# Kernel optimization log

Measured on AMD Instinct MI355X. Metric: run time of the kernel, lower is better.

Reference implementation:

```python
"""Hybrid bidirectional encoder block with parallel head groups (Hymba-style).

Each layer: RMSNorm -> ONE combined input projection whose columns are split between
  (A) a bidirectional gated linear attention group (GLA, chunked, low-rank data-dependent
      key-wise decay, separate decay parameters per direction, per-head RMS output norm)
  (B) a short gated convolution group  y = B * conv3(C * h)  (centred depthwise width-3)
Each group is multiplied by its own SiLU gate path (Mamba-block widening), the two group
outputs are concatenated over head groups and sent through ONE output projection, then a
plain residual add. A final RMSNorm closes the trunk.

Inputs:  x (BATCH, SEQ, D_MODEL) float32 plus per-layer parameters (leading DEPTH axis).
Output:  (BATCH, SEQ, D_MODEL)
"""
import jax, jax.numpy as jnp
from jax import lax
import numpy as np

D_MODEL = 1024
BATCH = 8
SEQ = 4096
DEPTH = 1

GLA_HEADS = 4
GLA_DK = 128
GLA_DV = 256
GLA_QK_W = GLA_HEADS * GLA_DK
GLA_V_W = GLA_HEADS * GLA_DV
GATE_RANK = 16
GATE_NORM = 16.0
CHUNK = 64
CONV_W = 1024
CONV_WIDTH = 3
MIX_W = GLA_V_W + CONV_W
SPLITS = [GLA_QK_W, GLA_QK_W, GLA_V_W, GLA_V_W, GATE_RANK, GATE_RANK,
          CONV_W, CONV_W, CONV_W, CONV_W]
IN_W = sum(SPLITS)
EPS = 1e-6


def rmsnorm(x, g):
    xf = x.astype(jnp.float32)
    y = xf * lax.rsqrt(jnp.mean(xf * xf, axis=-1, keepdims=True) + EPS)
    return (y * g.astype(jnp.float32)).astype(x.dtype)


def gla_direction(q, k, v, g, strict):
    """Chunked gated linear attention in one scan direction.
    q,k,g: (B,H,S,dk) float32, g = log decay (<=0); v: (B,H,S,dv).
    Output o_i = q_i^T S_i with S_i = sum_{j<=i (or j<i if strict)} diag(prod_{t=j+1..i} a_t) k_j v_j^T.
    """
    bsz, nh, s, dk = q.shape
    dv = v.shape[-1]
    n = s // CHUNK
    q = q.reshape(bsz, nh, n, CHUNK, dk)
    k = k.reshape(bsz, nh, n, CHUNK, dk)
    v = v.reshape(bsz, nh, n, CHUNK, dv)
    g = g.reshape(bsz, nh, n, CHUNK, dk)
    b = jnp.cumsum(g, axis=3)
    b_ref = b[:, :, :, CHUNK // 2:CHUNK // 2 + 1, :]
    att = jnp.einsum('bhncd,bhnjd->bhncj', q * jnp.exp(b - b_ref), k * jnp.exp(b_ref - b))
    mask = jnp.tril(jnp.ones((CHUNK, CHUNK), dtype=bool), k=-1 if strict else 0)
    att = jnp.where(mask, att, 0.0)
    o_intra = jnp.einsum('bhncj,bhnjv->bhncv', att, v)
    b_last = b[:, :, :, -1:, :]
    q_in = q * jnp.exp(b)
    k_out = k * jnp.exp(b_last - b)
    decay_chunk = jnp.exp(b_last[:, :, :, 0, :])
    xs = (jnp.moveaxis(q_in, 2, 0), jnp.moveaxis(k_out, 2, 0),
          jnp.moveaxis(v, 2, 0), jnp.moveaxis(decay_chunk, 2, 0))

    def step(state, inp):
        qc, kc, vc, dc = inp
        o = jnp.einsum('bhcd,bhdv->bhcv', qc, state)
        state = dc[..., None] * state + jnp.einsum('bhcd,bhcv->bhdv', kc, vc)
        return state, o

    s0 = jnp.zeros((bsz, nh, dk, dv), jnp.float32)
    _, o_inter = lax.scan(step, s0, xs)
    o = o_intra + jnp.moveaxis(o_inter, 0, 2)
    return o.reshape(bsz, nh, s, dv)


def to_heads(t, d):
    bsz, s, _ = t.shape
    return t.reshape(bsz, s, -1, d).transpose(0, 2, 1, 3)


def hybrid_mixer(h, w_in, w_gk_f, b_gk_f, w_gk_b, b_gk_b, gla_norm_g, conv_w, conv_b, w_out):
    bsz, s, _ = h.shape
    proj = jnp.einsum('bsd,de->bse', h, w_in)
    idx = np.cumsum(SPLITS)[:-1].tolist()
    (q, k, v, z_a, lr_f, lr_b, b_gate, c_gate, h_c, z_c) = jnp.split(proj, idx, axis=-1)
    f32 = jnp.float32
    q = to_heads(q.astype(f32), GLA_DK) * (GLA_DK ** -0.5)
    k = to_heads(k.astype(f32), GLA_DK)
    v = to_heads(v.astype(f32), GLA_DV)
    g_f = jax.nn.log_sigmoid(jnp.einsum('bsr,re->bse', lr_f.astype(f32), w_gk_f.astype(f32))
                             + b_gk_f.astype(f32)) / GATE_NORM
    g_b = jax.nn.log_sigmoid(jnp.einsum('bsr,re->bse', lr_b.astype(f32), w_gk_b.astype(f32))
                             + b_gk_b.astype(f32)) / GATE_NORM
    g_f = to_heads(g_f, GLA_DK)
    g_b = to_heads(g_b, GLA_DK)
    o_fwd = gla_direction(q, k, v, g_f, strict=False)
    flip = lambda t: jnp.flip(t, axis=2)
    o_bwd = flip(gla_direction(flip(q), flip(k), flip(v), flip(g_b), strict=True))
    o = o_fwd + o_bwd
    o = o * lax.rsqrt(jnp.mean(o * o, axis=-1, keepdims=True) + EPS) * gla_norm_g.astype(f32)
    y_a = o.transpose(0, 2, 1, 3).reshape(bsz, s, GLA_V_W)
    y_a = (y_a * jax.nn.silu(z_a.astype(f32))).astype(h.dtype)
    u = c_gate * h_c
    up = jnp.pad(u, ((0, 0), (1, 1), (0, 0)))
    conv = (conv_w[0] * up[:, :-2] + conv_w[1] * up[:, 1:-1] + conv_w[2] * up[:, 2:]) + conv_b
    y_c = b_gate * conv * jax.nn.silu(z_c)
    y = jnp.concatenate([y_a, y_c.astype(h.dtype)], axis=-1)
    return jnp.einsum('bse,ed->bsd', y, w_out)


def setup_inputs(seed: int = 0) -> dict:
    key = jax.random.key(seed)
    ks = jax.random.split(key, 14)
    nrm = lambda k_, shp, sc: jax.random.normal(k_, shp, jnp.float32) * sc
    return {
        "x": nrm(ks[0], (BATCH, SEQ, D_MODEL), 1.0),
        "norm_g": 1.0 + nrm(ks[1], (DEPTH, D_MODEL), 0.02),
        "w_in": nrm(ks[2], (DEPTH, D_MODEL, IN_W), D_MODEL ** -0.5),
        "w_gk_f": nrm(ks[3], (DEPTH, GATE_RANK, GLA_QK_W), GATE_RANK ** -0.5),
        "b_gk_f": nrm(ks[4], (DEPTH, GLA_QK_W), 0.1),
        "w_gk_b": nrm(ks[5], (DEPTH, GATE_RANK, GLA_QK_W), GATE_RANK ** -0.5),
        "b_gk_b": nrm(ks[6], (DEPTH, GLA_QK_W), 0.1),
        "gla_norm_g": 1.0 + nrm(ks[7], (DEPTH, GLA_DV), 0.02),
        "conv_w": nrm(ks[8], (DEPTH, CONV_WIDTH, CONV_W), CONV_WIDTH ** -0.5),
        "conv_b": nrm(ks[9], (DEPTH, CONV_W), 0.02),
        "w_out": nrm(ks[10], (DEPTH, MIX_W, D_MODEL), MIX_W ** -0.5),
        "final_g": 1.0 + nrm(ks[11], (D_MODEL,), 0.02),
    }


def reference(x, norm_g, w_in, w_gk_f, b_gk_f, w_gk_b, b_gk_b, gla_norm_g, conv_w, conv_b, w_out, final_g):
    for layer in range(DEPTH):
        h = rmsnorm(x, norm_g[layer])
        x = x + hybrid_mixer(h, w_in[layer], w_gk_f[layer], b_gk_f[layer], w_gk_b[layer],
                             b_gk_b[layer], gla_norm_g[layer], conv_w[layer], conv_b[layer],
                             w_out[layer])
    return rmsnorm(x, final_g)
```

## Files before the change

### kernel.hip

```cpp
#include <hip/hip_runtime.h>
#include <hip/hip_cooperative_groups.h>
#include <cstdio>
#include <cstdint>
namespace cg = cooperative_groups;
namespace pg8 {
#define PG8_LAS __attribute__((address_space(3)))
typedef unsigned short bf16_t;
typedef short bf16x8 __attribute__((ext_vector_type(8)));
typedef float f32x4 __attribute__((ext_vector_type(4)));
typedef unsigned u32x4 __attribute__((ext_vector_type(4)));
constexpr int BM = 256, BK = 64, HALF = 128, HTB = HALF * BK * 2  , STAGE_BYTES = 8 * HTB, NXCD = 8, WGM = 8;

__host__ __device__ __forceinline__ int lds_byte(int r, int c) { const int st = (r >> 4) * 2 + (c >> 5), rr = r & 15, cc = c & 31, ob = rr * 64 + cc * 2; return st * 1024 + (ob ^ (((ob >> 9) & 1) << 5)); }
__host__ __device__ __forceinline__ void stage_rc(int b, int& R, int& C) { const int st = b / 1024, sb = b % 1024, swz = sb ^ (((sb >> 9) & 1) << 5); R = (st >> 1) * 16 + swz / 64; C = (st & 1) * 32 + (swz % 64) / 2; }
__host__ __device__ __forceinline__ int perm32(int rho) { const int n = rho >> 4, i = rho & 15; return 8 * (i >> 2) + 4 * n + (i & 3); }

struct Unit { int pm, pn; };
struct Gemm { const bf16_t* A; const bf16_t* Bt; int M, N, K; };

struct StaticOrder {
    int nM, nN, nwg, G, c;
    __host__ __device__ void init(int M, int N, int G_, int c_) { nM = M / BM; nN = N / BM; nwg = nM * nN; G = G_; c = c_; }
    __host__ __device__ bool next(int i, Unit& u) const {
        const long L = (long)i * G + c; if (L >= nwg) return false;
// ... 303 lines not shown
#pragma unroll
    for (int i = 0; i < 8; ++i) { const size_t off = (tb + 8 * w + i) * 512 + col; qu[i] = *(const unsigned*)(c.Q + off); ku[i] = *(const unsigned*)(c.K + off); }
    { const int ni = next_item >= 0 ? next_item : item; const int n2 = (ni >> 2) & 63, b2 = ni >> 8; lrv = *(const f32x4*)(c.LR + ((size_t)b2 * SEQ + (size_t)n2 * CH) * 32 + tid * 4); }
    __syncthreads();
    LAS float* Zs = (LAS float*)(lds + 20480);
    { const int r16 = lane & 15, q = lane >> 4; const u32x4 z4 = {0u, 0u, 0u, 0u}; const f32x4 zero = {0.f, 0.f, 0.f, 0.f};
#pragma unroll
      for (int tt = 0; tt < 4; ++tt) { const LAS float* lr = lrs + (16 * tt + r16) * 32 + 8 * q; const f32x4 l0 = *(const LAS f32x4*)lr, l1 = *(const LAS f32x4*)(lr + 4);
          u32x4 bu; bu.x = pkbf(l0.x, l0.y); bu.y = pkbf(l0.z, l0.w); bu.z = pkbf(l1.x, l1.y); bu.w = pkbf(l1.z, l1.w);
          const u32x4 bfw = q < 2 ? bu : z4, bbw = q < 2 ? z4 : bu;
          const f32x4 zf = MFMA16(Aop, __builtin_bit_cast(bf16x8, bfw), zero), zb = MFMA16(Aop, __builtin_bit_cast(bf16x8, bbw), zero);
          *(LAS f32x4*)(Zs + (size_t)(16 * tt + r16) * 132 + 16 * w + 4 * q) = zf; *(LAS f32x4*)(Zs + (size_t)(64 + 16 * tt + r16) * 132 + 16 * w + 4 * q) = zb; } }
    __syncthreads();
    float g[2][8][2];
#pragma unroll
    for (int dir = 0; dir < 2; ++dir)
#pragma unroll
        for (int i = 0; i < 8; ++i) { const f32x2v z = *(const LAS f32x2v*)(Zs + (size_t)(dir * 64 + 8 * w + i) * 132 + d);
            g[dir][i][0] = logsig16(z.x + bgv[dir][0]); g[dir][i][1] = logsig16(z.y + bgv[dir][1]); }
#pragma unroll
    for (int dd = 0; dd < 2; ++dd) {
        float s = 0.f;
#pragma unroll
        for (int i = 0; i < 8; ++i) { s += g[0][i][dd]; g[0][i][dd] = s; }
        tots[(0 * 8 + w) * 128 + d + dd] = s;
        s = 0.f;
#pragma unroll
        for (int i = 7; i >= 0; --i) { s += g[1][i][dd]; g[1][i][dd] = s; }
        tots[(1 * 8 + w) * 128 + d + dd] = s;
    }
    if (w == 4) { gref[d] = g[0][0][0]; gref[d + 1] = g[0][0][1]; }
    if (w == 3) { gref[128 + d] = g[1][7][0]; gref[128 + d + 1] = g[1][7][1]; }
    __syncthreads();
    float pre[2][2], bref[2][2], ball[2][2];
#pragma unroll
    for (int dd = 0; dd < 2; ++dd) {
        float pf = 0.f, af = 0.f, rf = 0.f, pb = 0.f, ab = 0.f, rb = 0.f;
#pragma unroll
        for (int ww = 0; ww < 8; ++ww) { const float tf = tots[ww * 128 + d + dd], tbk = tots[(8 + ww) * 128 + d + dd];
            af += tf; ab += tbk; if (ww < w) pf += tf; if (ww > w) pb += tbk; if (ww < 4) rf += tf; if (ww > 3) rb += tbk; }
        pre[0][dd] = pf; pre[1][dd] = pb; ball[0][dd] = af; ball[1][dd] = ab;
        bref[0][dd] = rf + gref[d + dd]; bref[1][dd] = rb + gref[128 + d + dd];
    }
    if (w == 0) {
#pragma unroll
        for (int dir = 0; dir < 2; ++dir) { float* ev = c.EV + (size_t)((((b * 4 + h) * 2 + dir) * 64) + n) * 256;
            f32x2v e1; e1.x = __builtin_amdgcn_exp2f(bref[dir][0]); e1.y = __builtin_amdgcn_exp2f(bref[dir][1]);
            f32x2v e2; e2.x = __builtin_amdgcn_exp2f(ball[dir][0] - bref[dir][0]); e2.y = __builtin_amdgcn_exp2f(ball[dir][1] - bref[dir][1]);
            *(f32x2v*)(ev + d) = e1; *(f32x2v*)(ev + 128 + d) = e2; }
    }
    const size_t hb = ((size_t)(b * 4 + h) * SEQ + (size_t)n * CH) * 128 + d;
#pragma unroll
    for (int i = 0; i < 8; ++i) { const size_t off = hb + (size_t)(8 * w + i) * 128;
        const float q0 = bflo(qu[i]), q1 = bfhi(qu[i]), k0 = bflo(ku[i]), k1 = bfhi(ku[i]);
#pragma unroll
        for (int dir = 0; dir < 2; ++dir) {
            const float e0 = __builtin_amdgcn_exp2f(pre[dir][0] + g[dir][i][0] - bref[dir][0]), e1 = __builtin_amdgcn_exp2f(pre[dir][1] + g[dir][i][1] - bref[dir][1]);
            const float r0 = __builtin_amdgcn_rcpf(e0), r1 = __builtin_amdgcn_rcpf(e1);
            *(unsigned*)((dir ? c.QAB : c.QAF) + off) = pkbf(q0 * e0, q1 * e1);
            *(unsigned*)((dir ? c.KAB : c.KAF) + off) = pkbf(k0 * r0, k1 * r1); }
    }
}
__device__ __forceinline__ void unpack8(const u32x4 u, float (&f)[8]) { f[0] = bflo(u.x); f[1] = bfhi(u.x); f[2] = bflo(u.y); f[3] = bfhi(u.y); f[4] = bflo(u.z); f[5] = bfhi(u.z); f[6] = bflo(u.w); f[7] = bfhi(u.w); }
__device__ __forceinline__ void conv_item(const Ctx& c, int cb) {
    const int tid = threadIdx.x, ch = (tid & 127) * 8, tq = tid >> 7;
    float w0[8], w1[8], w2[8], bb[8];
#pragma unroll
    for (int e = 0; e < 8; ++e) { w0[e] = c.conv_w[ch + e]; w1[e] = c.conv_w[1024 + ch + e]; w2[e] = c.conv_w[2048 + ch + e]; bb[e] = c.conv_b[ch + e]; }
    const size_t t0 = (size_t)cb * 64 + 16 * tq; const int pos0 = (int)(t0 % SEQ);
    const u32x4 zero4 = {0u, 0u, 0u, 0u};
    float prev[8], cur[8];
    { u32x4 up = *(const u32x4*)(c.U + (pos0 > 0 ? t0 - 1 : t0) * 1024 + ch); if (pos0 == 0) up = zero4; unpack8(up, prev); }
    unpack8(*(const u32x4*)(c.U + t0 * 1024 + ch), cur);
#pragma unroll
    for (int hb = 0; hb < 2; ++hb) {
        u32x4 un[8], bzr[8];
#pragma unroll
        for (int i = 0; i < 8; ++i) { const size_t t = t0 + 8 * hb + i;
            { const bool inb = (pos0 + 8 * hb + i + 1 < SEQ); un[i] = *(const u32x4*)(c.U + (inb ? t + 1 : t) * 1024 + ch); if (!inb) un[i] = zero4; }
            bzr[i] = *(const u32x4*)(c.BZ + t * 1024 + ch); }
#pragma unroll
        for (int i = 0; i < 8; ++i) { const size_t t = t0 + 8 * hb + i; float nxt[8], bz[8], y[8];
            unpack8(un[i], nxt); unpack8(bzr[i], bz);
#pragma unroll
            for (int e = 0; e < 8; ++e) { y[e] = bz[e] * (w0[e] * prev[e] + w1[e] * cur[e] + w2[e] * nxt[e] + bb[e]); prev[e] = cur[e]; cur[e] = nxt[e]; }
            u32x4 o; o.x = pkbf(y[0], y[1]); o.y = pkbf(y[2], y[3]); o.z = pkbf(y[4], y[5]); o.w = pkbf(y[6], y[7]);
            *(u32x4*)(c.Y + t * 2048 + 1024 + ch) = o; }
    }
}
__device__ __forceinline__ void phase2(const Ctx& c, LAS unsigned char* lds) {
    {
        const int G4 = (int)gridDim.x >> 2, h = (int)blockIdx.x & 3; int p = (int)blockIdx.x >> 2;
        if ((int)blockIdx.x < 4 * G4) {
            const int col = h * 128 + 2 * (threadIdx.x & 63);
            float bgv[2][2];
#pragma unroll
            for (int dir = 0; dir < 2; ++dir) { const float* bg = dir ? c.bgb : c.bgf; const f32x2v bb = *(const f32x2v*)(bg + col); bgv[dir][0] = bb.x; bgv[dir][1] = bb.y; }
            bf16x8 Aop;
            { const int lane_ = threadIdx.x & 63, w_ = __builtin_amdgcn_readfirstlane(threadIdx.x >> 6), q_ = lane_ >> 4; const float* Wsrc = q_ < 2 ? c.wgf : c.wgb;
              const int dcol = h * 128 + 16 * w_ + (lane_ & 15), r0 = 8 * (q_ & 1); float t_[8];
#pragma unroll
              for (int j = 0; j < 8; ++j) t_[j] = Wsrc[(r0 + j) * 512 + dcol];
              u32x4 au; au.x = pkbf(t_[0], t_[1]); au.y = pkbf(t_[2], t_[3]); au.z = pkbf(t_[4], t_[5]); au.w = pkbf(t_[6], t_[7]); Aop = __builtin_bit_cast(bf16x8, au); }
            f32x4 lrv = (f32x4){0.f, 0.f, 0.f, 0.f};
            if (p < 512) { const int n0 = p & 63, b0 = p >> 6; lrv = *(const f32x4*)(c.LR + ((size_t)b0 * SEQ + (size_t)n0 * CH) * 32 + threadIdx.x * 4); }
            for (; p < 512; p += G4) { const int pn = p + G4; gla_pre_item(c, p * 4 + h, pn < 512 ? pn * 4 + h : -1, lrv, Aop, bgv, lds); }
        }
    }
}

constexpr int L_SET = 44032, L_QA = 0, L_KA = 17408, L_V = 34816, L_ATT = 88064  , L_XT = 106496, L_EV = 123904  , L_CV = 125952;
typedef short s16x4 __attribute__((ext_vector_type(4)));
typedef short v4i16_t __attribute__((ext_vector_type(4)));
__device__ __forceinline__ bf16x8 lds16(LAS unsigned char* p) { return *(const LAS bf16x8*)p; }
__device__ __forceinline__ bf16x8 lds_tr(LAS unsigned char* p0, int pitch4) {
    const s16x4 lo = __builtin_bit_cast(s16x4, __builtin_amdgcn_ds_read_tr16_b64_v4i16((LAS v4i16_t*)p0));
    const s16x4 hi = __builtin_bit_cast(s16x4, __builtin_amdgcn_ds_read_tr16_b64_v4i16((LAS v4i16_t*)(p0 + pitch4)));
    return __builtin_shufflevector(lo, hi, 0, 1, 2, 3, 4, 5, 6, 7);
}
#define LDS_BAR() do { asm volatile("s_waitcnt lgkmcnt(0)" ::: "memory"); __builtin_amdgcn_s_barrier(); asm volatile("" ::: "memory"); } while (0)
struct ScanStage { u32x4 q[2], k[2], v, ev, cu0, cu1, cu2, cbz; };
__device__ __forceinline__ void scan_item(const Ctx& c, int item, LAS unsigned char* lds) {
    const int dvs = item & 3, dir = (item >> 2) & 1, h = (item >> 3) & 3, b = item >> 5;
    const int tid = threadIdx.x, lane = tid & 63, w = __builtin_amdgcn_readfirstlane(tid >> 6), r = lane & 15, q = lane >> 4;
    const bf16_t* QA = (dir ? c.QAB : c.QAF) + (size_t)(b * 4 + h) * SEQ * 128;
    const bf16_t* KA = (dir ? c.KAB : c.KAF) + (size_t)(b * 4 + h) * SEQ * 128;
    const bf16_t* Vh = c.V + (size_t)((b * 4 + h) * 4 + dvs) * SEQ * 64;
    bf16_t* O = dir ? c.Y + (size_t)b * SEQ * 2048 + h * 256 + dvs * 64 : c.OF + (size_t)((b * 4 + h) * 4 + dvs) * SEQ * 64;
    const int opitch = dir ? 2048 : 64;
    const float* EV = c.EV + (size_t)(((b * 4 + h) * 2 + dir) * 64) * 256;
    f32x4 T[4];
#pragma unroll
    for (int i = 0; i < 4; ++i) T[i] = (f32x4){0.f, 0.f, 0.f, 0.f};
    ScanStage R0, R1;
    const int cch = (tid & 127) * 8; const size_t ctok0 = (size_t)item * 128 + (tid >> 7);
    f32x4 cw0[2], cw1[2], cw2[2], cwb[2];
#pragma unroll
    for (int e = 0; e < 2; ++e) { cw0[e] = *(const f32x4*)(c.conv_w + cch + 4 * e); cw1[e] = *(const f32x4*)(c.conv_w + 1024 + cch + 4 * e); cw2[e] = *(const f32x4*)(c.conv_w + 2048 + cch + 4 * e); cwb[e] = *(const f32x4*)(c.conv_b + cch + 4 * e); }
    u32x2* const dummy = (u32x2*)((unsigned char*)c.ssq + 480 * MiB) + (size_t)blockIdx.x * 512 + tid;
#define SCAN_LOAD(R, ss, CV) do { const int nn_ = dir ? 63 - (ss) : (ss); \
        (R).q[0] = *(const u32x4*)(QA + (size_t)nn_ * 8192 + tid * 8); (R).q[1] = *(const u32x4*)(QA + (size_t)nn_ * 8192 + 4096 + tid * 8); \
        (R).k[0] = *(const u32x4*)(KA + (size_t)nn_ * 8192 + tid * 8); (R).k[1] = *(const u32x4*)(KA + (size_t)nn_ * 8192 + 4096 + tid * 8); \
        (R).v = *(const u32x4*)(Vh + (size_t)nn_ * 4096 + tid * 8); \
        (R).ev = *(const u32x4*)(EV + (size_t)nn_ * 256 + (tid & 63) * 4); \
        if (CV) { const size_t t_ = ctok0 + 4 * (((ss) - 1) >> 1); const int p_ = (int)(t_ & (SEQ - 1)); \
          (R).cu0 = *(const u32x4*)(c.U + (p_ > 0 ? t_ - 1 : t_) * 1024 + cch); (R).cu1 = *(const u32x4*)(c.U + t_ * 1024 + cch); \
          (R).cu2 = *(const u32x4*)(c.U + (p_ + 1 < SEQ ? t_ + 1 : t_) * 1024 + cch); (R).cbz = *(const u32x4*)(c.BZ + t_ * 1024 + cch); } } while (0)
#define SCAN_PUT(R, set, CV) do { LAS unsigned char* sb_ = lds + (set) * L_SET; \
        *(LAS u32x4*)(sb_ + L_QA + (tid >> 4) * 272 + (tid & 15) * 16) = (R).q[0]; *(LAS u32x4*)(sb_ + L_QA + (32 + (tid >> 4)) * 272 + (tid & 15) * 16) = (R).q[1]; \
        *(LAS u32x4*)(sb_ + L_KA + (tid >> 4) * 272 + (tid & 15) * 16) = (R).k[0]; *(LAS u32x4*)(sb_ + L_KA + (32 + (tid >> 4)) * 272 + (tid & 15) * 16) = (R).k[1]; \
        *(LAS u32x4*)(sb_ + L_V + (tid >> 3) * 144 + (tid & 7) * 16) = (R).v; \
        *(LAS u32x4*)(lds + L_EV + (set) * 1024 + (tid & 63) * 16) = (R).ev;     \
        if (CV) { *(LAS u32x4*)(lds + L_CV + tid * 16) = (R).cu0; *(LAS u32x4*)(lds + L_CV + 8192 + tid * 16) = (R).cu1; *(LAS u32x4*)(lds + L_CV + 16384 + tid * 16) = (R).cu2; *(LAS u32x4*)(lds + L_CV + 24576 + tid * 16) = (R).cbz; } } while (0)
    const int jt = w & 3, tt0 = 2 * (w >> 2), vt = w & 3;
    const int rowoff272 = r * 272 + q * 16, rowoff144 = r * 144 + q * 16;
    const int troff272 = (8 * q + ((lane >> 2) & 3)) * 272 + (lane & 3) * 8, troff144 = (8 * q + ((lane >> 2) & 3)) * 144 + (lane & 3) * 8;
    f32x4 e2prev = (f32x4){1.f, 1.f, 1.f, 1.f};
#define SCAN_ATT(setx, abuf) do { LAS unsigned char* sx_ = lds + (setx) * L_SET; LAS unsigned char* ab_ = lds + L_ATT + (abuf) * 9216; \
        f32x4 c0 = (f32x4){0.f, 0.f, 0.f, 0.f}, c1 = c0; \
        _Pragma("unroll") for (int ks = 0; ks < 4; ++ks) { \
            const bf16x8 a = lds16(sx_ + L_KA + (16 * jt) * 272 + rowoff272 + ks * 64); \
            const bf16x8 b0 = lds16(sx_ + L_QA + (16 * tt0) * 272 + rowoff272 + ks * 64); \
            const bf16x8 b1 = lds16(sx_ + L_QA + (16 * (tt0 + 1)) * 272 + rowoff272 + ks * 64); \
            c0 = MFMA16(a, b0, c0); c1 = MFMA16(a, b1, c1); } \
        const int j0 = 16 * jt + 4 * q; \
        _Pragma("unroll") for (int half = 0; half < 2; ++half) { const int t = 16 * (tt0 + half) + r; const f32x4 cc = half ? c1 : c0; float v[4]; \
            _Pragma("unroll") for (int i = 0; i < 4; ++i) { const int j = j0 + i; const bool keep = dir ? (j > t) : (j <= t); v[i] = keep ? cc[i] : 0.f; } \
            u32x2 o; o.x = pkbf(v[0], v[1]); o.y = pkbf(v[2], v[3]); \
            *(LAS u32x2*)(ab_ + t * 144 + j0 * 2) = o; } } while (0)
#define SCAN_CONV(pi) do { const size_t ct_ = ctok0 + 4 * (pi); const int cpos_ = (int)(ct_ & (SEQ - 1)); \
        u32x4 cup_ = *(const LAS u32x4*)(lds + L_CV + tid * 16); const u32x4 cuc_ = *(const LAS u32x4*)(lds + L_CV + 8192 + tid * 16); \
        u32x4 cun_ = *(const LAS u32x4*)(lds + L_CV + 16384 + tid * 16); const u32x4 cbz_ = *(const LAS u32x4*)(lds + L_CV + 24576 + tid * 16); \
        if (cpos_ == 0) cup_ = (u32x4){0u, 0u, 0u, 0u}; if (cpos_ + 1 >= SEQ) cun_ = (u32x4){0u, 0u, 0u, 0u}; \
        float up_[8], uc_[8], un_[8], bz_[8]; unpack8(cup_, up_); unpack8(cuc_, uc_); unpack8(cun_, un_); unpack8(cbz_, bz_); \
        float y_[8]; \
        _Pragma("unroll") for (int e = 0; e < 8; ++e) y_[e] = bz_[e] * (cw0[e >> 2][e & 3] * up_[e] + cw1[e >> 2][e & 3] * uc_[e] + cw2[e >> 2][e & 3] * un_[e] + cwb[e >> 2][e & 3]); \
        u32x4 yo; yo.x = pkbf(y_[0], y_[1]); yo.y = pkbf(y_[2], y_[3]); yo.z = pkbf(y_[4], y_[5]); yo.w = pkbf(y_[6], y_[7]); \
        *(u32x4*)(c.Y + ct_ * 2048 + 1024 + cch) = yo; } while (0)
    SCAN_LOAD(R0, 0, 0); SCAN_PUT(R0, 0, 0);
    SCAN_LOAD(R0, 1, 1); SCAN_LOAD(R1, 2, 0);
    LDS_BAR();
    SCAN_ATT(0, 0);
#pragma unroll
    for (int k = 0; k < 6; ++k) { asm volatile("" ::: "memory"); *dummy = (u32x2){0u, 0u}; }
    asm volatile("s_waitcnt lgkmcnt(0)" ::: "memory");
#define SCAN_STEP(s, R, CV) do { \
        LAS unsigned char* sb = lds + ((s) & 1) * L_SET; const int n = dir ? 63 - (s) : (s); \
        SCAN_PUT(R, ((s) + 1) & 1, CV); \
        SCAN_LOAD(R, ((s) + 3 < 64 ? (s) + 3 : 63), CV);   \
        { const f32x4 e1v_ = *(const LAS f32x4*)(lds + L_EV + ((s) & 1) * 1024 + (16 * w + 4 * q) * 4), e2v_ = *(const LAS f32x4*)(lds + L_EV + ((s) & 1) * 1024 + 512 + (16 * w + 4 * q) * 4); \
          const f32x4 fcur = e1v_ * e2prev; e2prev = e2v_; \
          _Pragma("unroll") for (int v2 = 0; v2 < 4; ++v2) { T[v2] = T[v2] * fcur; \
              u32x2 o; o.x = pkbf(T[v2][0], T[v2][1]); o.y = pkbf(T[v2][2], T[v2][3]); \
              *(LAS u32x2*)(lds + L_XT + (16 * v2 + r) * 272 + (16 * w + 4 * q) * 2) = o; } } \
        LDS_BAR(); \
        { LAS unsigned char* ab = lds + L_ATT + ((s) & 1) * 9216; \
            _Pragma("unroll") for (int ks = 0; ks < 2; ++ks) { \
                const bf16x8 a = lds_tr(sb + L_KA + (32 * ks) * 272 + troff272 + (16 * w) * 2, 4 * 272); \
                _Pragma("unroll") for (int v2 = 0; v2 < 4; ++v2) { const bf16x8 bb = lds_tr(sb + L_V + (32 * ks) * 144 + troff144 + (16 * v2) * 2, 4 * 144); T[v2] = MFMA16(a, bb, T[v2]); } } \
            f32x4 o0 = (f32x4){0.f, 0.f, 0.f, 0.f}, o1 = o0; \
            _Pragma("unroll") for (int ks = 0; ks < 2; ++ks) { \
                const bf16x8 a = lds_tr(sb + L_V + (32 * ks) * 144 + troff144 + (16 * vt) * 2, 4 * 144); \
                const bf16x8 b0 = lds16(ab + (16 * tt0) * 144 + rowoff144 + ks * 64); \
                const bf16x8 b1 = lds16(ab + (16 * (tt0 + 1)) * 144 + rowoff144 + ks * 64); \
                o0 = MFMA16(a, b0, o0); o1 = MFMA16(a, b1, o1); } \
            _Pragma("unroll") for (int ks = 0; ks < 4; ++ks) { \
                const bf16x8 a = lds16(lds + L_XT + (16 * vt) * 272 + rowoff272 + ks * 64); \
                const bf16x8 b0 = lds16(sb + L_QA + (16 * tt0) * 272 + rowoff272 + ks * 64); \
                const bf16x8 b1 = lds16(sb + L_QA + (16 * (tt0 + 1)) * 272 + rowoff272 + ks * 64); \
                o0 = MFMA16(a, b0, o0); o1 = MFMA16(a, b1, o1); } \
            u32x2 p0, p1; p0.x = pkbf(o0[0], o0[1]); p0.y = pkbf(o0[2], o0[3]); p1.x = pkbf(o1[0], o1[1]); p1.y = pkbf(o1[2], o1[3]); \
            *(u32x2*)(O + ((size_t)n * 64 + 16 * tt0 + r) * opitch + 16 * vt + 4 * q) = p0; \
            *(u32x2*)(O + ((size_t)n * 64 + 16 * (tt0 + 1) + r) * opitch + 16 * vt + 4 * q) = p1; \
        } \
        SCAN_ATT(((s) + 1) & 1, ((s) + 1) & 1); \
        if (CV) SCAN_CONV((s) >> 1); \
        LDS_BAR(); \
    } while (0)
    for (int s2 = 0; s2 < 64; s2 += 2) { SCAN_STEP(s2, R0, 1); SCAN_STEP(s2 + 1, R1, 0); }
#undef SCAN_ATT
#undef SCAN_CONV
#undef SCAN_STEP
#undef SCAN_LOAD
#undef SCAN_PUT
}
__device__ __forceinline__ void phase3(const Ctx& c, LAS unsigned char* lds) {
    const int G = gridDim.x, bx = blockIdx.x;
    const int vcu = (G % 8 == 0) ? (bx % 8) * (G / 8) + bx / 8 : bx;
    for (int it = vcu; it < 256; it += G) scan_item(c, it, lds);
}

__device__ __forceinline__ void phase4(const Ctx& c) {
    const int tid = threadIdx.x, lane = tid & 63, w = tid >> 6;
    const int gw = blockIdx.x * 8 + w, NGW = gridDim.x * 8;
    const int hh = lane >> 4, dvs = (lane >> 2) & 3, kk = lane & 3;
    float gn[16];
#pragma unroll
    for (int e = 0; e < 16; ++e) gn[e] = c.gng[(lane & 15) * 16 + e];
    for (int m0 = gw * 2; m0 < M; m0 += NGW * 2) {
        u32x4 ra[2][2], rb[2][2], rz[2][2];
#pragma unroll
        for (int rr = 0; rr < 2; ++rr) { const int m = m0 + rr; const int bb = m >> 12, ss = m & 4095;
            const size_t ooff = ((size_t)(((bb * 4 + hh) * 4 + dvs) * 4096 + ss)) * 64 + kk * 16; const size_t zoff = (size_t)m * 1024 + lane * 16;
            ra[rr][0] = __builtin_nontemporal_load((const u32x4*)(c.OF + ooff)); ra[rr][1] = __builtin_nontemporal_load((const u32x4*)(c.OF + ooff + 8));
            rb[rr][0] = *(const u32x4*)(c.Y + (size_t)m * 2048 + lane * 16); rb[rr][1] = *(const u32x4*)(c.Y + (size_t)m * 2048 + lane * 16 + 8);
            rz[rr][0] = __builtin_nontemporal_load((const u32x4*)(c.ZA + zoff)); rz[rr][1] = __builtin_nontemporal_load((const u32x4*)(c.ZA + zoff + 8)); }
#pragma unroll
        for (int rr = 0; rr < 2; ++rr) { const int m = m0 + rr;
            float a[16], bq[16], z[16];
            { float t[8]; unpack8(ra[rr][0], t); for (int e = 0; e < 8; ++e) a[e] = t[e]; unpack8(ra[rr][1], t); for (int e = 0; e < 8; ++e) a[8 + e] = t[e]; }
            { float t[8]; unpack8(rb[rr][0], t); for (int e = 0; e < 8; ++e) bq[e] = t[e]; unpack8(rb[rr][1], t); for (int e = 0; e < 8; ++e) bq[8 + e] = t[e]; }
            { float t[8]; unpack8(rz[rr][0], t); for (int e = 0; e < 8; ++e) z[e] = t[e]; unpack8(rz[rr][1], t); for (int e = 0; e < 8; ++e) z[8 + e] = t[e]; }
            float s = 0.f;
#pragma unroll
            for (int e = 0; e < 16; ++e) { a[e] += bq[e]; s += a[e] * a[e]; }
#pragma unroll
            for (int o = 1; o < 16; o <<= 1) s += __shfl_xor(s, o);
            const float rs = 1.0f / sqrtf(s * (1.0f / 256.0f) + EPS);
            float y[16];
#pragma unroll
            for (int e = 0; e < 16; ++e) y[e] = a[e] * rs * gn[e] * silu_f(z[e]);
            u32x4 o0, o1; o0.x = pkbf(y[0], y[1]); o0.y = pkbf(y[2], y[3]); o0.z = pkbf(y[4], y[5]); o0.w = pkbf(y[6], y[7]);
            o1.x = pkbf(y[8], y[9]); o1.y = pkbf(y[10], y[11]); o1.z = pkbf(y[12], y[13]); o1.w = pkbf(y[14], y[15]);
            *(u32x4*)(c.Y + (size_t)m * 2048 + lane * 16) = o0; *(u32x4*)(c.Y + (size_t)m * 2048 + lane * 16 + 8) = o1; }
    }
}

struct EpiOutNorm {
    static constexpr bool PERM = false, AFTER_DRAIN = false;
    const float* X; float* O; unsigned char* ws; const float* fg;
    __device__ __forceinline__ void operator()(f32x4 (&acc)[2][2][4][2], const pg8::Unit& u, int wr, int wc, int fr, int fq) const {
        float* const ssq = (float*)(ws + WS_SSQ); unsigned* const cnt = (unsigned*)(ws + WS_SSQ + 256 * 1024);
        const int row0 = u.pm * 256 + wr * 64 + fr, col0 = u.pn * 256 + wc * 32 + 4 * fq;
#pragma unroll
        for (int ai = 0; ai < 2; ++ai)
#pragma unroll
            for (int m = 0; m < 4; ++m) { const int row = row0 + ai * 128 + m * 16; const size_t off = (size_t)row * 1024 + col0; float s = 0.f;
#pragma unroll
                for (int bj = 0; bj < 2; ++bj)
#pragma unroll
                    for (int n = 0; n < 2; ++n) { const f32x4 xv = __builtin_nontemporal_load((const f32x4*)(X + off + bj * 128 + n * 16)); const f32x4 o = xv + acc[ai][bj][m][n];
                        acc[ai][bj][m][n] = o; s += (o[0] * o[0] + o[1] * o[1]) + (o[2] * o[2] + o[3] * o[3]); }
                s += __shfl_xor(s, 16); s += __shfl_xor(s, 32);
                if (fq == 0) atomicAdd(ssq + row, s);
                if (m & 1) asm volatile("" ::: "memory"); }
        asm volatile("s_waitcnt vmcnt(0)" ::: "memory");
        unsigned* cw = cnt + (u.pm * 2 + wr) * 64;
        if ((threadIdx.x & 63) == 0) __hip_atomic_fetch_add(cw, 1u, __ATOMIC_RELAXED, __HIP_MEMORY_SCOPE_AGENT);
        unsigned polls = 0;
        while ((unsigned)__builtin_amdgcn_readfirstlane(__hip_atomic_load(cw, __ATOMIC_RELAXED, __HIP_MEMORY_SCOPE_AGENT)) < 16u) { __builtin_amdgcn_s_sleep(2); if (++polls > (1u << 22)) break; }
        asm volatile("" ::: "memory");
#pragma unroll
        for (int ai = 0; ai < 2; ++ai)
#pragma unroll
            for (int m = 0; m < 4; ++m) { const int row = row0 + ai * 128 + m * 16; const size_t off = (size_t)row * 1024 + col0;
                const float rs = 1.0f / sqrtf(__hip_atomic_load(ssq + row, __ATOMIC_RELAXED, __HIP_MEMORY_SCOPE_AGENT) * (1.0f / DM) + EPS);
#pragma unroll
                for (int bj = 0; bj < 2; ++bj)
#pragma unroll
                    for (int n = 0; n < 2; ++n) __builtin_nontemporal_store(acc[ai][bj][m][n] * rs * *(const f32x4*)(fg + col0 + bj * 128 + n * 16), (f32x4*)(O + off + bj * 128 + n * 16));
                asm volatile("" ::: "memory"); }
    }
};
#define XB_TMO      128
#define XB_XCNT(j)  (256  + 64 * (j))
#define XB_XSUB(j)  (1280 + 64 * (j))
#define XB_XGEN(j)  (2304 + 64 * (j))
#define XB_TOP      3328
#define XB_TOPGEN   3392
#define XCD_BAR_WORDS 3456
#define XB_SPIN_CAP (1u << 18)

__device__ __forceinline__ unsigned xb_ld(unsigned* p)              { return __hip_atomic_load(p, __ATOMIC_RELAXED, __HIP_MEMORY_SCOPE_AGENT); }
__device__ __forceinline__ unsigned xb_add(unsigned* p, unsigned v) { return __hip_atomic_fetch_add(p, v, __ATOMIC_RELAXED, __HIP_MEMORY_SCOPE_AGENT); }
__device__ __forceinline__ unsigned xb_xcc_id() { return (unsigned)__builtin_amdgcn_s_getreg((3 << 11) | 20) & 0xFu; }
#define XB_SPIN(cond, bar) do { unsigned _sp = 0; while (cond) { __builtin_amdgcn_s_sleep(1); \
    if ((++_sp & 255u) == 0u) { if (xb_ld(&(bar)[XB_TMO])) break; if (_sp > XB_SPIN_CAP) { atomicAdd(&(bar)[XB_TMO], 1u); break; } } } } while (0)

struct XcdBarrier {
    unsigned* bar; unsigned x;
    volatile LAS unsigned* st;
};

__device__ __forceinline__ XcdBarrier xcd_barrier_post(unsigned* bar, volatile LAS unsigned* st) {
    XcdBarrier b; b.bar = bar; b.x = xb_xcc_id(); b.st = st;
    if (threadIdx.x == 0) (void)xb_add(&bar[XB_XCNT(b.x)], 1u);
    return b;
}
__device__ __forceinline__ void xcd_barrier_complete(unsigned* bar, unsigned x, unsigned& nloc, unsigned& nx) {
    const unsigned G = gridDim.x * gridDim.y * gridDim.z;
    unsigned sum, cnt, mine, sp = 0u;
    for (;;) {
        sum = 0u; cnt = 0u; mine = 0u;
#pragma unroll
        for (unsigned j = 0; j < 16; ++j) { const unsigned c = xb_ld(&bar[XB_XCNT(j)]); sum += c; cnt += (c > 0u) ? 1u : 0u; mine = (j == x) ? c : mine; }
        if (sum == G) break;
        __builtin_amdgcn_s_sleep(1);
        if ((++sp & 255u) == 0u) { if (xb_ld(&bar[XB_TMO])) break; if (sp > XB_SPIN_CAP) { atomicAdd(&bar[XB_TMO], 1u); break; } }
    }
    nloc = mine > 0u ? mine : 1u; nx = cnt > 0u ? cnt : 1u;
}

__device__ __forceinline__ void xcd_barrier(const XcdBarrier& b) {
    asm volatile("s_waitcnt vmcnt(0)" ::: "memory");
    __syncthreads();
    if (threadIdx.x == 0) {
        unsigned* bar = b.bar;
        __builtin_amdgcn_s_waitcnt(0);
        unsigned nloc = b.st[0], nx = b.st[1];
        if (nloc == 0u) { xcd_barrier_complete(bar, b.x, nloc, nx); b.st[0] = nloc; b.st[1] = nx; }
        const unsigned old = xb_add(&bar[XB_XSUB(b.x)], 1u);
        const unsigned gen = old / nloc;
        if (old + 1u == (gen + 1u) * nloc) {
            __builtin_amdgcn_fence(__ATOMIC_RELEASE, "agent");
            asm volatile("s_waitcnt vmcnt(0)" ::: "memory");
            const unsigned og = xb_add(&bar[XB_TOP], 1u);
            const unsigned tg = og / nx;
            if (og + 1u == (tg + 1u) * nx) xb_add(&bar[XB_TOPGEN], 1u);
            else XB_SPIN(xb_ld(&bar[XB_TOPGEN]) == tg, bar);
            __builtin_amdgcn_fence(__ATOMIC_ACQUIRE, "agent");
            xb_add(&bar[XB_XGEN(b.x)], 1u);
            asm volatile("s_waitcnt vmcnt(0)" ::: "memory");
        } else {
            XB_SPIN(xb_ld(&bar[XB_XGEN(b.x)]) == gen, bar);
            __builtin_amdgcn_fence(__ATOMIC_ACQUIRE, "agent");
            asm volatile("s_waitcnt vmcnt(0)" ::: "memory");
        }
    }
    __syncthreads();
}


struct Args { const float* in[12]; float* out; unsigned char* ws; int ph_lo, ph_hi; };
typedef const __attribute__((address_space(4))) Args* KArgs;
__device__ __forceinline__ KArgs kargs() { auto p = __builtin_amdgcn_kernarg_segment_ptr(); asm volatile("" : "+s"(p)); return (KArgs)p; }
__device__ __forceinline__ Ctx make_ctx(KArgs a) {
    Ctx c;
    c.x = a->in[0]; c.norm_g = a->in[1]; c.w_in = a->in[2]; c.wgf = a->in[3]; c.bgf = a->in[4]; c.wgb = a->in[5]; c.bgb = a->in[6];
    c.gng = a->in[7]; c.conv_w = a->in[8]; c.conv_b = a->in[9]; c.w_out = a->in[10]; c.final_g = a->in[11];
    c.out = a->out; unsigned char* ws = a->ws;
    c.ssq = (float*)(ws + WS_SSQ); c.cnt = (unsigned*)(ws + WS_SSQ + 256 * 1024); c.LR = (float*)(ws + WS_LR); c.EV = (float*)(ws + WS_EV);
    c.WOT = (bf16_t*)(ws + WS_WOT); c.WINT = (bf16_t*)(ws + WS_WINT); c.V = (bf16_t*)(ws + WS_V); c.ZA = (bf16_t*)(ws + WS_ZA); c.Y = (bf16_t*)(ws + WS_Y);
    c.Q = (bf16_t*)(ws + WS_Q); c.K = (bf16_t*)(ws + WS_K); c.U = (bf16_t*)(ws + WS_U); c.BZ = (bf16_t*)(ws + WS_BZ);
    c.OF = (bf16_t*)(ws + WS_OF); c.OB = (bf16_t*)(ws + WS_OB);
    unsigned char* ob = (unsigned char*)a->out;
    c.XB = (bf16_t*)ob; c.QAF = (bf16_t*)ob; c.KAF = (bf16_t*)(ob + 32 * MiB); c.QAB = (bf16_t*)(ob + 64 * MiB); c.KAB = (bf16_t*)(ob + 96 * MiB);
    return c;
}
__global__ void __launch_bounds__(512, 2) mk_fwd(Args a) {
    extern __shared__ __attribute__((aligned(16))) unsigned char lds_raw[];
    LAS unsigned char* lds = (LAS unsigned char*)lds_raw;
    const int lo = a.ph_lo, hi = a.ph_hi;
#define IN(k) (lo <= (k) && (k) < hi)
    volatile LAS unsigned* barw = (volatile LAS unsigned*)(lds + L_BARW);
    if (threadIdx.x == 0) { barw[0] = 0u; barw[1] = 0u; }
    __syncthreads();
    (void)xcd_barrier_post((unsigned*)(kargs()->ws + WS_BAR), barw);
    if (lo < 0) cg::this_grid().sync();
#define SEAM(k) do { if (IN(k) && IN((k) + 1)) { XcdBarrier xb_; xb_.bar = (unsigned*)(kargs()->ws + WS_BAR); xb_.x = xb_xcc_id(); xb_.st = barw; xcd_barrier(xb_); } } while (0)
    if (IN(0)) { const Ctx c = make_ctx(kargs()); phase0(c, lds); __syncthreads(); }
    SEAM(0);
    if (IN(1)) {
        KArgs ka = kargs(); unsigned char* ws = ka->ws;
        pg8::Gemm g{(const bf16_t*)ka->out, (const bf16_t*)(ws + WS_WINT), M, NPAD, DM}; pg8::StaticOrder S; S.init(M, NPAD, (int)gridDim.x, (int)blockIdx.x);
        EpiIn E{ws};
        pg8::gemm_phase<EpiIn, pg8::StaticOrder, true, true>(lds, g, S, E);
    }
    SEAM(1);
    if (IN(2)) { const Ctx c = make_ctx(kargs()); phase2(c, lds); }
    SEAM(2);
    if (IN(3)) { const Ctx c = make_ctx(kargs()); phase3(c, lds); }
    SEAM(3);
    if (IN(4)) { const Ctx c = make_ctx(kargs()); phase4(c); }
    SEAM(4);
    if (IN(5)) {
        KArgs ka = kargs(); unsigned char* ws = ka->ws;
        pg8::Gemm g{(const bf16_t*)(ws + WS_Y), (const bf16_t*)(ws + WS_WOT), M, DM, MIXW}; pg8::StaticOrder S; S.init(M, DM, (int)gridDim.x, (int)blockIdx.x);
        EpiOutNorm E{ka->in[0], ka->out, ws, ka->in[11]};
        pg8::gemm_phase<EpiOutNorm, pg8::StaticOrder, true, true>(lds, g, S, E);
    }
#undef IN
#undef SEAM
}

extern "C" void kernel_launch(void* const* d_in, const int* in_sizes, int n_in, void* d_out, int out_size, void* d_ws, size_t ws_size, hipStream_t stream) {
    static int grid = 0;
    if (grid == 0) {
        if (n_in != 12 || out_size != M * DM || ws_size < WS_END) { fprintf(stderr, "kernel_launch: unexpected shapes (n_in %d out %d ws %zu)\n", n_in, out_size, ws_size); grid = -1; return; }
        int dev = 0, cus = 0, per_cu = 0;
        (void)hipGetDevice(&dev); (void)hipDeviceGetAttribute(&cus, hipDeviceAttributeMultiprocessorCount, dev);
        (void)hipFuncSetAttribute((const void*)mk_fwd, hipFuncAttributeMaxDynamicSharedMemorySize, LDS_BYTES);
        (void)hipOccupancyMaxActiveBlocksPerMultiprocessor(&per_cu, (const void*)mk_fwd, 512, LDS_BYTES);
        if (per_cu < 1) per_cu = 1;
        (void)hipGetLastError();
        grid = cus * per_cu;
    }
    if (grid < 0) return;
    Args a{};
    for (int i = 0; i < 12; ++i) a.in[i] = (const float*)d_in[i];
    a.out = (float*)d_out; a.ws = (unsigned char*)d_ws;
#if MK_MULTI
    for (int p = 0; p < NPH; ++p) { a.ph_lo = p; a.ph_hi = p + 1; hipLaunchKernelGGL(mk_fwd, dim3(grid), dim3(512), LDS_BYTES, stream, a);
#ifdef PROBE_DUP
        if (((PROBE_DUP >> p) & 1) && p == 5) (void)hipMemsetAsync((char*)d_ws + WS_SSQ, 0, 512 * 1024, stream);
        if ((PROBE_DUP >> p) & 1) hipLaunchKernelGGL(mk_fwd, dim3(grid), dim3(512), LDS_BYTES, stream, a);
#endif
    }
#else
    a.ph_lo = 0; a.ph_hi = NPH;
    (void)hipMemsetAsync((char*)d_ws + WS_BAR, 0, 3456 * 4, stream);
    void* args[] = {&a};
    hipError_t e = hipLaunchCooperativeKernel((const void*)mk_fwd, dim3(grid), dim3(512), args, LDS_BYTES, stream);
    if (e != hipSuccess) fprintf(stderr, "cooperative launch failed: %s (grid %d)\n", hipGetErrorString(e), grid);
#endif
}
```

Before: 872.0 us.

## Compute low-rank gate columns in a dedicated skinny MFMA pass instead of padded GEMM tile

The input projection previously ran over NPAD columns, which included 32 low-rank gate columns padded up to a full 256-wide tile. The GEMM now covers only the first 7168 columns, and a separate lr_phase computes the 32 gate-rank outputs. That phase stages those weight rows in LDS and uses per-wave 16-row MFMA tasks that write fp32 results to WS_LR. This removes a mostly-wasted output tile column per row block. The risk is that downstream consumers must read LR from the new buffer, and the extra pass reads the activations once more.

After: 862.9 us, median of 2. No clear change (-1.0%).

```diff
diff --git a/kernel.hip b/kernel.hip
--- a/kernel.hip
+++ b/kernel.hip
@@ -629,6 +629,34 @@
                 asm volatile("" ::: "memory"); }
     }
 };
+__device__ __forceinline__ void lr_phase(const bf16_t* XB, const bf16_t* WLR  , float* LR, LAS unsigned char* lds) {
+    const int tid = threadIdx.x, lane = tid & 63, w = tid >> 6, r = lane & 15, q = lane >> 4;
+    constexpr int WP = 2064;
+#pragma unroll
+    for (int i = 0; i < 8; ++i) { const int p = tid + 512 * i, n = p >> 7, c16 = p & 127;
+        *(LAS u32x4*)(lds + n * WP + c16 * 16) = *(const u32x4*)(WLR + (size_t)n * DM + c16 * 8); }
+    __syncthreads();
+    const int NGW = gridDim.x * 8;
+    for (int task = blockIdx.x * 8 + w; task < M / 16; task += NGW) {
+        const bf16_t* arow = XB + (size_t)(task * 16 + r) * DM + 8 * q;
+        f32x4 c0 = (f32x4){0.f, 0.f, 0.f, 0.f}, c1 = c0;
+#pragma unroll
+        for (int hf = 0; hf < 2; ++hf) {
+            bf16x8 a[16];
+#pragma unroll
+            for (int ks = 0; ks < 16; ++ks) a[ks] = *(const bf16x8*)(arow + 32 * (16 * hf + ks));
+#pragma unroll
+            for (int ks = 0; ks < 16; ++ks) { const int kk = 16 * hf + ks;
+                const bf16x8 b0 = *(const LAS bf16x8*)(lds + r * WP + (32 * kk + 8 * q) * 2), b1 = *(const LAS bf16x8*)(lds + (16 + r) * WP + (32 * kk + 8 * q) * 2);
+                c0 = MFMA16(b0, a[ks], c0); c1 = MFMA16(b1, a[ks], c1); }
+            asm volatile("" ::: "memory");
+        }
+        float* o = LR + (size_t)(task * 16 + r) * 32 + 4 * q;
+        *(f32x4*)o = c0; *(f32x4*)(o + 16) = c1;
+    }
+    __syncthreads();
+}
+
 #define XB_TMO      128
 #define XB_XCNT(j)  (256  + 64 * (j))
 #define XB_XSUB(j)  (1280 + 64 * (j))
@@ -729,7 +757,8 @@
     SEAM(0);
     if (IN(1)) {
         KArgs ka = kargs(); unsigned char* ws = ka->ws;
-        pg8::Gemm g{(const bf16_t*)ka->out, (const bf16_t*)(ws + WS_WINT), M, NPAD, DM}; pg8::StaticOrder S; S.init(M, NPAD, (int)gridDim.x, (int)blockIdx.x);
+        lr_phase((const bf16_t*)ka->out, (const bf16_t*)(ws + WS_WINT) + (size_t)7168 * DM, (float*)(ws + WS_LR), lds);
+        pg8::Gemm g{(const bf16_t*)ka->out, (const bf16_t*)(ws + WS_WINT), M, 7168, DM}; pg8::StaticOrder S; S.init(M, 7168, (int)gridDim.x, (int)blockIdx.x);
         EpiIn E{ws};
         pg8::gemm_phase<EpiIn, pg8::StaticOrder, true, true>(lds, g, S, E);
     }
```
